# Kernel optimization log

Hardware: AMD Instinct MI355X
Metric: run time of the kernel (lower is better)

## Reference

```python
import jax
import jax.numpy as jnp
from jax import lax


D_MODEL = 1024
BATCH = 2
SEQ = 8192
DEPTH = 2

N_A_LAYERS = DEPTH // 2
N_B_LAYERS = DEPTH - N_A_LAYERS
Q_BLOCK = 128
NEG_INF = -1e30
NORM_EPS = 1e-6

NSA_HEADS = 16
NSA_GROUPS = 4
NSA_HPG = NSA_HEADS // NSA_GROUPS
NSA_DH = 64
CMP_BLOCK = 32
CMP_STRIDE = 16
CMP_HIDDEN = 256
SLC_BLOCK = 64
SLC_TOP = 16
WINDOW = 512
FORCE_SCORE = 1e4
NSA_IN_WIDTH = NSA_HEADS * NSA_DH + 6 * NSA_GROUPS * NSA_DH + 3 * NSA_HEADS

MLA_HEADS = 8
QK_NOPE = 128
QK_ROPE = 64
MLA_V = 128
Q_LORA = 384
KV_LORA = 256
ROPE_THETA = 10000.0

FFN_HIDDEN = -(-8 * D_MODEL // (3 * 256)) * 256


def rms_norm(x, g):
    xf = x.astype(jnp.float32)
    y = xf * lax.rsqrt(jnp.mean(xf * xf, axis=-1, keepdims=True) + NORM_EPS)
    return (y * g.astype(jnp.float32)).astype(x.dtype)


def masked_softmax(s, mask):
    p = jax.nn.softmax(jnp.where(mask, s, NEG_INF), axis=-1)
    return jnp.where(mask, p, 0.0)


def alibi_slopes(n):
    return 2.0 ** (-8.0 * jnp.arange(1, n + 1, dtype=jnp.float32) / n)


def rope_tables(T):
    inv = ROPE_THETA ** (-jnp.arange(0, QK_ROPE, 2, dtype=jnp.float32) / QK_ROPE)
    ang = jnp.arange(T, dtype=jnp.float32)[:, None] * inv[None, :]
    return jnp.cos(ang), jnp.sin(ang)


def apply_rope(x, cos, sin):
    c = cos[None, :, None, :].astype(x.dtype)
    s = sin[None, :, None, :].astype(x.dtype)
    x1, x2 = jnp.split(x, 2, axis=-1)
    return jnp.concatenate([x1 * c - x2 * s, x1 * s + x2 * c], axis=-1)


def swiglu(h, w_gate_up, w_down):
    gate, up = jnp.split(h @ w_gate_up, 2, axis=-1)
    return (jax.nn.silu(gate) * up) @ w_down


_gather_bg = jax.vmap(jax.vmap(lambda src, idx: src[idx]))


def nsa_mixer(h, w_in, q_norm, kcmp_norm, kslc_norm, kwin_norm, pos_k, pos_v,
              k_w1, k_b1, k_w2, v_w1, v_b1, v_w2, w_out):
    B, T, _ = h.shape
    G, HG, DH = NSA_GROUPS, NSA_HPG, NSA_DH
    f32 = jnp.float32
    qw, kvw = NSA_HEADS * DH, G * DH
    cuts = [qw + i * kvw for i in range(7)]
    parts = jnp.split(h @ w_in, cuts, axis=-1)
    q = rms_norm(parts[0].reshape(B, T, G, HG, DH), q_norm)
    kc, vc, ksl, vsl, kw, vw = [a.reshape(B, T, G, DH) for a in parts[1:7]]
    gates = jax.nn.sigmoid(parts[7].astype(f32)).astype(h.dtype).reshape(B, T, G, HG, 3)

    n_cmp = (T - CMP_BLOCK) // CMP_STRIDE + 1
    cmp_j = jnp.arange(n_cmp)
    cmp_idx = cmp_j[:, None] * CMP_STRIDE + jnp.arange(CMP_BLOCK)[None, :]

    def compress(a, pe, w1, b1, w2):
        blk = a[:, cmp_idx] + pe[:, None, :].astype(a.dtype)
        blk = jnp.swapaxes(blk, 2, 3).reshape(B, n_cmp, G, CMP_BLOCK * DH)
        return jax.nn.gelu(blk @ w1 + b1) @ w2

    k_cmp = rms_norm(compress(kc, pos_k, k_w1, k_b1, k_w2), kcmp_norm)
    v_cmp = compress(vc, pos_v, v_w1, v_b1, v_w2)
    k_sel_src = jnp.swapaxes(rms_norm(ksl, kslc_norm), 1, 2)
    v_sel_src = jnp.swapaxes(vsl, 1, 2)
    pad = ((0, 0), (WINDOW, 0), (0, 0), (0, 0))
    kw_pad = jnp.pad(rms_norm(kw, kwin_norm), pad)
    vw_pad = jnp.pad(vw, pad)

    slopes = alibi_slopes(NSA_HEADS).reshape(G, HG)[:, :, None, None]
    scale = DH ** -0.5
    n_slc = T // SLC_BLOCK
    n_top = min(SLC_TOP, n_slc)
    n_sel = n_top * SLC_BLOCK
    cmp_end = cmp_j * CMP_STRIDE + CMP_BLOCK - 1
    cmp_mid = (cmp_j * CMP_STRIDE).astype(f32) + 0.5 * (CMP_BLOCK - 1)
    slc_i = jnp.arange(n_slc)
    overlap = ((cmp_j[:, None] * CMP_STRIDE <= slc_i[None, :] * SLC_BLOCK + SLC_BLOCK - 1)
               & (cmp_end[:, None] >= slc_i[None, :] * SLC_BLOCK)).astype(f32)
    win_off = jnp.arange(WINDOW + Q_BLOCK)
    in_blk = jnp.arange(SLC_BLOCK)

    def block(s0):
        t = s0 + jnp.arange(Q_BLOCK)
        tf = t.astype(f32)
        qb = lax.dynamic_slice_in_dim(q, s0, Q_BLOCK, axis=1)
        gb = lax.dynamic_slice_in_dim(gates, s0, Q_BLOCK, axis=1)
        s_c = (jnp.einsum('bqghd,bjgd->bghqj', qb, k_cmp).astype(f32) * scale
               - slopes * (tf[:, None] - cmp_mid[None, :]))
        p_c = masked_softmax(s_c, cmp_end[None, :] <= t[:, None])
        o_c = jnp.einsum('bghqj,bjgd->bqghd', p_c.astype(v_cmp.dtype), v_cmp)
        imp = jnp.einsum('bghqj,ji->bgqi', p_c, overlap)
        cur = (t // SLC_BLOCK)[:, None]
        valid = slc_i[None, :] * SLC_BLOCK <= t[:, None]
        forced = (slc_i[None, :] == 0) | (slc_i[None, :] == cur) | (slc_i[None, :] == cur - 1)
        score = jnp.where(valid, imp + jnp.where(forced, FORCE_SCORE, 0.0), -1.0)
        _, top = lax.top_k(score, n_top)
        sel_pos = (top[..., None] * SLC_BLOCK + in_blk).reshape(B, G, Q_BLOCK * n_sel)
        k_s = _gather_bg(k_sel_src, sel_pos).reshape(B, G, Q_BLOCK, n_sel, DH)
        v_s = _gather_bg(v_sel_src, sel_pos).reshape(B, G, Q_BLOCK, n_sel, DH)
        sel_pos = sel_pos.reshape(B, G, 1, Q_BLOCK, n_sel)
        s_s = (jnp.einsum('bqghd,bgqnd->bghqn', qb, k_s).astype(f32) * scale
               - slopes * (tf[:, None] - sel_pos.astype(f32)))
        p_s = masked_softmax(s_s, sel_pos <= t[:, None])
        o_s = jnp.einsum('bghqn,bgqnd->bqghd', p_s.astype(v_s.dtype), v_s)
        k_w = lax.dynamic_slice_in_dim(kw_pad, s0, WINDOW + Q_BLOCK, axis=1)
        v_w = lax.dynamic_slice_in_dim(vw_pad, s0, WINDOW + Q_BLOCK, axis=1)
        kpos = s0 - WINDOW + win_off
        dist = t[:, None] - kpos[None, :]
        s_w = (jnp.einsum('bqghd,bkgd->bghqk', qb, k_w).astype(f32) * scale
               - slopes * dist.astype(f32))
        p_w = masked_softmax(s_w, (dist >= 0) & (dist < WINDOW) & (kpos[None, :] >= 0))
        o_w = jnp.einsum('bghqk,bkgd->bqghd', p_w.astype(v_w.dtype), v_w)
        o = gb[..., 0:1] * o_c + gb[..., 1:2] * o_s + gb[..., 2:3] * o_w
        return o.reshape(B, Q_BLOCK, NSA_HEADS * DH)

    starts = jnp.arange(T // Q_BLOCK, dtype=jnp.int32) * Q_BLOCK
    o = jnp.swapaxes(lax.map(block, starts), 0, 1).reshape(B, T, NSA_HEADS * DH)
    return o @ w_out


def shared_mla_kv(x, kv_norm, kv_w_a, kv_c_norm, kv_w_b, kv_k_norm, cos, sin):
    B, T, _ = x.shape
    kv_a = rms_norm(x, kv_norm) @ kv_w_a
    c_kv = rms_norm(kv_a[..., :KV_LORA], kv_c_norm)
    k_pe = kv_a[..., KV_LORA:]
    kv = (c_kv @ kv_w_b).reshape(B, T, MLA_HEADS, QK_NOPE + MLA_V)
    k = jnp.concatenate([kv[..., :QK_NOPE],
                         jnp.broadcast_to(k_pe[:, :, None, :], (B, T, MLA_HEADS, QK_ROPE))], axis=-1)
    k = rms_norm(k, kv_k_norm)
    k = jnp.concatenate([k[..., :QK_NOPE], apply_rope(k[..., QK_NOPE:], cos, sin)], axis=-1)
    return k, kv[..., QK_NOPE:]


def mla_mixer(h, k, v, w_q_a, q_a_norm, w_q_b, q_norm, w_out, cos, sin):
    B, T, _ = h.shape
    q = (rms_norm(h @ w_q_a, q_a_norm) @ w_q_b).reshape(B, T, MLA_HEADS, QK_NOPE + QK_ROPE)
    q = rms_norm(q, q_norm)
    q = jnp.concatenate([q[..., :QK_NOPE], apply_rope(q[..., QK_NOPE:], cos, sin)], axis=-1)
    scale = (QK_NOPE + QK_ROPE) ** -0.5
    kpos = jnp.arange(T)

    def block(s0):
        t = s0 + jnp.arange(Q_BLOCK)
        qb = lax.dynamic_slice_in_dim(q, s0, Q_BLOCK, axis=1)
        s = jnp.einsum('bqhd,bkhd->bhqk', qb, k).astype(jnp.float32) * scale
        p = masked_softmax(s, kpos[None, :] <= t[:, None])
        o = jnp.einsum('bhqk,bkhd->bqhd', p.astype(v.dtype), v)
        return o.reshape(B, Q_BLOCK, MLA_HEADS * MLA_V)

    starts = jnp.arange(T // Q_BLOCK, dtype=jnp.int32) * Q_BLOCK
    o = jnp.swapaxes(lax.map(block, starts), 0, 1).reshape(B, T, MLA_HEADS * MLA_V)
    return o @ w_out


def setup_inputs(seed: int = 0) -> dict:
    key = jax.random.key(seed)
    ks = iter(jax.random.split(key, 32))
    f32 = jnp.float32

    def w(shape, fan_in):
        return jax.random.normal(next(ks), shape, f32) * (fan_in ** -0.5)

    def gain(shape):
        return 1.0 + 0.02 * jax.random.normal(next(ks), shape, f32)

    def small(shape, s):
        return s * jax.random.normal(next(ks), shape, f32)

    NA, NB, D = N_A_LAYERS, N_B_LAYERS, D_MODEL
    flat = CMP_BLOCK * NSA_DH
    return {
        'x': jax.random.normal(next(ks), (BATCH, SEQ, D), f32),
        'a_attn_norm': gain((NA, D)),
        'a_w_in': w((NA, D, NSA_IN_WIDTH), D),
        'a_q_norm': gain((NA, NSA_DH)),
        'a_kcmp_norm': gain((NA, NSA_DH)),
        'a_kslc_norm': gain((NA, NSA_DH)),
        'a_kwin_norm': gain((NA, NSA_DH)),
        'a_cmp_pos_k': small((NA, CMP_BLOCK, NSA_DH), 0.02),
        'a_cmp_pos_v': small((NA, CMP_BLOCK, NSA_DH), 0.02),
        'a_cmp_k_w1': w((NA, flat, CMP_HIDDEN), flat),
        'a_cmp_k_b1': small((NA, CMP_HIDDEN), 0.01),
        'a_cmp_k_w2': w((NA, CMP_HIDDEN, NSA_DH), CMP_HIDDEN),
        'a_cmp_v_w1': w((NA, flat, CMP_HIDDEN), flat),
        'a_cmp_v_b1': small((NA, CMP_HIDDEN), 0.01),
        'a_cmp_v_w2': w((NA, CMP_HIDDEN, NSA_DH), CMP_HIDDEN),
        'a_w_out': w((NA, NSA_HEADS * NSA_DH, D), NSA_HEADS * NSA_DH),
        'kv_norm': gain((D,)),
        'kv_w_a': w((D, KV_LORA + QK_ROPE), D),
        'kv_c_norm': gain((KV_LORA,)),
        'kv_w_b': w((KV_LORA, MLA_HEADS * (QK_NOPE + MLA_V)), KV_LORA),
        'kv_k_norm': gain((QK_NOPE + QK_ROPE,)),
        'b_attn_norm': gain((NB, D)),
        'b_w_q_a': w((NB, D, Q_LORA), D),
        'b_q_a_norm': gain((NB, Q_LORA)),
        'b_w_q_b': w((NB, Q_LORA, MLA_HEADS * (QK_NOPE + QK_ROPE)), Q_LORA),
        'b_q_norm': gain((NB, QK_NOPE + QK_ROPE)),
        'b_w_out': w((NB, MLA_HEADS * MLA_V, D), MLA_HEADS * MLA_V),
        'ffn_norm': gain((DEPTH, D)),
        'ffn_w_gate_up': w((DEPTH, D, 2 * FFN_HIDDEN), D),
        'ffn_w_down': w((DEPTH, FFN_HIDDEN, D), FFN_HIDDEN),
    }


def reference(x, a_attn_norm, a_w_in, a_q_norm, a_kcmp_norm, a_kslc_norm, a_kwin_norm,
              a_cmp_pos_k, a_cmp_pos_v, a_cmp_k_w1, a_cmp_k_b1, a_cmp_k_w2,
              a_cmp_v_w1, a_cmp_v_b1, a_cmp_v_w2, a_w_out,
              kv_norm, kv_w_a, kv_c_norm, kv_w_b, kv_k_norm,
              b_attn_norm, b_w_q_a, b_q_a_norm, b_w_q_b, b_q_norm, b_w_out,
              ffn_norm, ffn_w_gate_up, ffn_w_down):
    T = x.shape[1]
    cos, sin = rope_tables(T)
    shared_k = None
    shared_v = None
    for layer in range(DEPTH):
        if layer < N_A_LAYERS:
            i = layer
            x = x + nsa_mixer(rms_norm(x, a_attn_norm[i]), a_w_in[i], a_q_norm[i],
                              a_kcmp_norm[i], a_kslc_norm[i], a_kwin_norm[i],
                              a_cmp_pos_k[i], a_cmp_pos_v[i],
                              a_cmp_k_w1[i], a_cmp_k_b1[i], a_cmp_k_w2[i],
# ... rest of the reference not shown
```

## Files before the change

kernel.hip:

```cpp
#include <hip/hip_runtime.h>
#include <hip/hip_cooperative_groups.h>
#include <stdint.h>
#include <string.h>
#include <stdio.h>
namespace cg = cooperative_groups;

#ifndef COOP
#define COOP 1
#endif

typedef unsigned short bf16_t;
typedef short bf16x8 __attribute__((ext_vector_type(8)));
typedef float f32x4 __attribute__((ext_vector_type(4)));
typedef unsigned u32x4 __attribute__((ext_vector_type(4)));
typedef unsigned u32x2 __attribute__((ext_vector_type(2)));
typedef unsigned long long u64;
#define DEV __device__ __forceinline__

constexpr int T = 8192, M = 16384;
constexpr float EPS = 1e-6f;
constexpr float LOG2E = 1.4426950408889634f;
constexpr float QSCALE_NSA = 0.125f * LOG2E;
constexpr float QSCALE_MLA = 0.07216878364870322f * LOG2E;

// ... 151 lines not shown
#pragma unroll 8
        for (int k = kl; k < 2048; k += 16) a += pe[k] * w1[(size_t)k * 256 + col];
        a += __shfl_xor(a, 16); a += __shfl_xor(a, 32);
        float* red = (float*)smem;
        __syncthreads();
        if ((tid & 63) < 16) red[(tid >> 6) * 16 + (tid & 15)] = a;
        __syncthreads();
        if (tid < 16) ((float*)(p.ws + OFF_B1))[which * 256 + col] = b1[col] + ((red[tid] + red[16 + tid]) + (red[32 + tid] + red[48 + tid]));
        __syncthreads();
    }
    {
        const float* x = p.in[IN_X];
        bf16_t* xb = (bf16_t*)(p.ws + OFF_XB);
        float* ss = (float*)(p.ws + OFF_SS);
        const int lane = tid & 63;
        for (int row = (blockIdx.x * 4 + (tid >> 6)) * 2; row < M; row += gridDim.x * 8) {
            float4 v[2][4];
#pragma unroll
            for (int r = 0; r < 2; ++r)
#pragma unroll
                for (int i = 0; i < 4; ++i) v[r][i] = *(const float4*)(x + (size_t)(row + r) * 1024 + i * 256 + lane * 4);
#pragma unroll
            for (int r = 0; r < 2; ++r) {
                float s_ = 0.f;
#pragma unroll
                for (int i = 0; i < 4; ++i) {
                    s_ += v[r][i].x * v[r][i].x + v[r][i].y * v[r][i].y + v[r][i].z * v[r][i].z + v[r][i].w * v[r][i].w;
                    st_bf16x4(xb + (size_t)(row + r) * XBLD + i * 256 + lane * 4, (f32x4){v[r][i].x, v[r][i].y, v[r][i].z, v[r][i].w});
                }
                s_ = wave_sum(s_);
                if (lane == 0) ss[row + r] = s_;
            }
        }
        for (int i = blockIdx.x * 256 + tid; i < 5 * M; i += gridDim.x * 256) ss[M + i] = 0.f;
    }
}

#define LAS __attribute__((address_space(3)))
#define RAW_BARRIER() do { asm volatile("s_waitcnt lgkmcnt(0)" ::: "memory"); __builtin_amdgcn_s_barrier(); asm volatile("" ::: "memory"); } while (0)
DEV void glds16_asm(const void* gsrc, unsigned lds_dst) {
    asm volatile("s_mov_b32 m0, %1\n\ts_nop 0\n\tglobal_load_lds_dwordx4 %0, off" :: "v"(gsrc), "s"(lds_dst) : "m0", "memory");
}


struct RowLin { long lda; DEV long operator()(int r) const { return (long)r * lda; } };
struct RowCmp { int colbase; DEV long operator()(int r) const { const int bg = r >> 9; int j = r & 511; if (j > 510) j = 510;
    return ((long)((bg >> 2) * T + 16 * j)) * 2048 + colbase + (bg & 3) * 64; } };

DEV void glds16_s(const void* sbase, unsigned voff, unsigned lds_dst) {
    asm volatile("s_mov_b32 m0, %2\n\ts_nop 0\n\tglobal_load_lds_dwordx4 %0, %1" :: "v"(voff), "s"(sbase), "s"(lds_dst) : "m0", "memory");
}

template <class RowMap, class Epi>
DEV void gemm_tile(const RowMap& rm, const bf16_t* __restrict__ A, long a_kstep, const bf16_t* __restrict__ Bt, int K, int tm, int tn, const Epi& epi, unsigned char* smem, int ldb_over = 0) {
    const int tid = threadIdx.x, lane = tid & 63, w = tid >> 6, wm = w >> 1, wn = w & 1, fr = lane & 15, fq = lane >> 4;
    const bf16_t* As = (const bf16_t*)smem;
    const size_t ldb_ = ldb_over ? (size_t)ldb_over : (size_t)K + 64;
    unsigned aoff[4], boff[4];
#pragma unroll
    for (int i = 0; i < 4; ++i) {
        const int row = 8 * (4 * w + i) + (lane >> 3), c = (lane & 7) ^ ((4 * i + (lane >> 4)) & 7);
        aoff[i] = (unsigned)((rm(tm * 128 + row) + c * 8) * 2);
        boff[i] = (unsigned)(((size_t)(tn * 128 + row) * ldb_ + c * 8) * 2);
    }
    const unsigned lds_u = (unsigned)(unsigned long long)(LAS unsigned char*)smem + (unsigned)(4 * w) * 1024u;
    unsigned la[2][4];
#pragma unroll
    for (int b_ = 0; b_ < 2; ++b_)
#pragma unroll
        for (int i = 0; i < 4; ++i) la[b_][i] = (unsigned)__builtin_amdgcn_readfirstlane((int)(lds_u + (unsigned)b_ * 32768u + (unsigned)i * 1024u));
#define GEMM_ISSUE(kt_, buf_) do { const bf16_t* ab_ = A + (long)(kt_) * a_kstep; const bf16_t* bb_ = Bt + (long)(kt_) * 64; \
        _Pragma("unroll") for (int i_ = 0; i_ < 4; ++i_) { glds16_s(ab_, aoff[i_], la[buf_][i_]); glds16_s(bb_, boff[i_], la[buf_][i_] + 16384u); } } while (0)
#define GEMM_ISSUE1(kt_, buf_, i_) do { glds16_s(A + (long)(kt_) * a_kstep, aoff[i_], la[buf_][i_]); glds16_s(Bt + (long)(kt_) * 64, boff[i_], la[buf_][i_] + 16384u); } while (0)
    f32x4 acc[4][4];
#pragma unroll
    for (int a = 0; a < 4; ++a)
#pragma unroll
        for (int b = 0; b < 4; ++b) acc[a][b] = (f32x4){0.f, 0.f, 0.f, 0.f};
    const int nk = K >> 6;
    const int fsw = (fr >> 1) & 7;
    __syncthreads();
    GEMM_ISSUE(0, 0);
    for (int kt = 0; kt < nk; ++kt) {
        asm volatile("s_waitcnt vmcnt(0)" ::: "memory");
        RAW_BARRIER();
        const bool nxt = kt + 1 < nk;
        const int bo = (kt & 1) * 16384;
#pragma unroll
        for (int ks = 0; ks < 2; ++ks) {
            bf16x8 af[4], bfr[4];
#pragma unroll
            for (int i = 0; i < 4; ++i) { af[i] = *(const bf16x8*)(As + bo + (wm * 64 + i * 16 + fr) * 64 + (((ks * 4 + fq) ^ fsw) * 8)); bfr[i] = *(const bf16x8*)(As + bo + 8192 + (wn * 64 + i * 16 + fr) * 64 + (((ks * 4 + fq) ^ fsw) * 8)); }
#pragma unroll
            for (int mi = 0; mi < 4; ++mi) {
#pragma unroll
                for (int ni = 0; ni < 4; ++ni) acc[mi][ni] = mfma16(bfr[ni], af[mi], acc[mi][ni]);
                if (ks == 0 && nxt) { if (kt & 1) GEMM_ISSUE1(kt + 1, 0, mi); else GEMM_ISSUE1(kt + 1, 1, mi); }
            }
        }
    }
#undef GEMM_ISSUE
#undef GEMM_ISSUE1
    epi(acc, tm * 128 + wm * 64, tn * 128 + wn * 64, fr, fq);
}

template <class Epi>
DEV void gemm_tile_big(long lda, const bf16_t* __restrict__ A, const bf16_t* __restrict__ Bt, int K, int tm, int tn, const Epi& epi, unsigned char* smem) {
    bf16_t* As = (bf16_t*)smem; bf16_t* Bs = As + 256 * 64;
    const int tid = threadIdx.x, lane = tid & 63, w = tid >> 6, wm = w >> 1, wn = w & 1, fr = lane & 15, fq = lane >> 4;
    const int c0_ = (tid & 7) * 8;
// ... 69 lines not shown
struct EpiInProj {
    const float* ss0; const float* qn; const float* kslcn; const float* kwinn; bf16_t* proj; bf16_t* vslt; bf16_t* vwt; float* gates; unsigned char* smem;
    DEV void operator()(f32x4 (&acc)[4][4], int row0, int col0, int fr, int fq) const {
        const int cb = col0 >> 6;
        if (cb >= 41) return;
#pragma unroll
        for (int mi = 0; mi < 4; ++mi) {
            const float rstd = rsqrtf(ss0[row0 + mi * 16 + fr] * (1.f / 1024.f) + EPS);
#pragma unroll
            for (int ni = 0; ni < 4; ++ni) acc[mi][ni] *= rstd;
        }
        const bool isq = cb < 16, isksl = (cb >= 24 && cb < 28), iskw = (cb >= 32 && cb < 36);
        if (isq || isksl || iskw) {
            const int dstcol = isq ? cb * 64 : (isksl ? 1536 + (cb - 24) * 64 : 1792 + (cb - 32) * 64);
            const float extra = isq ? QSCALE_NSA : 1.f;
#pragma unroll
            for (int mi = 0; mi < 4; ++mi) {
                float ss = 0.f;
#pragma unroll
                for (int ni = 0; ni < 4; ++ni) { const f32x4 v = acc[mi][ni]; ss += v[0] * v[0] + v[1] * v[1] + v[2] * v[2] + v[3] * v[3]; }
                ss = quad_sum(ss);
                const float r2 = rsqrtf(ss * (1.f / 64.f) + EPS) * extra;
                const long row = row0 + mi * 16 + fr;
#pragma unroll
                for (int ni = 0; ni < 4; ++ni) {
                    const f32x4 gq = *(const f32x4*)(qn + ni * 16 + fq * 4), gs = *(const f32x4*)(kslcn + ni * 16 + fq * 4), gw = *(const f32x4*)(kwinn + ni * 16 + fq * 4);
                    const f32x4 g4 = isq ? gq : (isksl ? gs : gw);
                    st_bf16x4(proj + row * 2048 + dstcol + ni * 16 + fq * 4, acc[mi][ni] * r2 * g4);
                }
            }
        } else if ((cb >= 16 && cb < 24)) {
            const int dstcol = 1024 + (cb - 16) * 64;
#pragma unroll
            for (int mi = 0; mi < 4; ++mi) { const long row = row0 + mi * 16 + fr;
#pragma unroll
                for (int ni = 0; ni < 4; ++ni) st_bf16x4(proj + row * 2048 + dstcol + ni * 16 + fq * 4, acc[mi][ni]); }
        } else if ((cb >= 28 && cb < 32) || (cb >= 36 && cb < 40)) {
            bf16_t* dst = cb < 32 ? vslt : vwt; const int g = cb < 32 ? cb - 28 : cb - 36;
            const int b = row0 >> 13, t0 = row0 & (T - 1);
            const float one4[4] = {1.f, 1.f, 1.f, 1.f};
            store_vt_tile(acc, one4, dst + ((long)((b * 4 + g) * 64)) * T + t0, T, smem, fr, fq);
        } else if (cb == 40) {
#pragma unroll
            for (int mi = 0; mi < 4; ++mi) { const long row = row0 + mi * 16 + fr;
#pragma unroll
                for (int ni = 0; ni < 3; ++ni) { f32x4 v = acc[mi][ni];
#pragma unroll
                    for (int r = 0; r < 4; ++r) v[r] = sigmoidf_(v[r]);
                    *(f32x4*)(gates + row * 48 + ni * 16 + fq * 4) = v; } }
        }
    }
};

struct EpiCmp1P {
    float* part;
    DEV void operator()(f32x4 (&acc)[4][4], int row0, int col0, int fr, int fq) const {
#pragma unroll
        for (int mi = 0; mi < 4; ++mi)
#pragma unroll
            for (int ni = 0; ni < 4; ++ni) *(f32x4*)(part + (long)(row0 + mi * 16 + fr) * 256 + col0 + ni * 16 + fq * 4) = acc[mi][ni];
    }
};

struct EpiCmp1 {
    const float* b1; bf16_t* hid;
    DEV void operator()(f32x4 (&acc)[4][4], int row0, int col0, int fr, int fq) const {
#pragma unroll
        for (int ni = 0; ni < 4; ++ni) { const f32x4 bv = *(const f32x4*)(b1 + col0 + ni * 16 + fq * 4);
#pragma unroll
            for (int mi = 0; mi < 4; ++mi) { f32x4 v = acc[mi][ni] + bv;
#pragma unroll
                for (int r = 0; r < 4; ++r) { const float x = v[r]; const float u = 0.7978845608028654f * (x + 0.044715f * x * x * x); v[r] = x * sigmoidf_(2.f * u); }
                st_bf16x4(hid + (long)(row0 + mi * 16 + fr) * 256 + col0 + ni * 16 + fq * 4, v); } }
    }
};

struct EpiCmp2 {
    int which; const float* gain; bf16_t* kcmp; bf16_t* vcmpt;
    DEV void operator()(f32x4 (&acc)[4][4], int row0, int col0, int fr, int fq) const {
        if (col0 != 0) return;
        if (which == 0) {
#pragma unroll
            for (int mi = 0; mi < 4; ++mi) {
                float ss = 0.f;
#pragma unroll
                for (int ni = 0; ni < 4; ++ni) { const f32x4 v = acc[mi][ni]; ss += v[0] * v[0] + v[1] * v[1] + v[2] * v[2] + v[3] * v[3]; }
                ss = quad_sum(ss);
                const float r2 = rsqrtf(ss * (1.f / 64.f) + EPS);
                const long row = row0 + mi * 16 + fr;
#pragma unroll
                for (int ni = 0; ni < 4; ++ni) { const f32x4 g4 = *(const f32x4*)(gain + ni * 16 + fq * 4); st_bf16x4(kcmp + row * 64 + ni * 16 + fq * 4, acc[mi][ni] * r2 * g4); }
            }
        } else {
#pragma unroll
            for (int mi = 0; mi < 4; ++mi) { const int row = row0 + mi * 16 + fr, bg = row >> 9, j = row & 511;
#pragma unroll
                for (int ni = 0; ni < 4; ++ni)
#pragma unroll
                    for (int r = 0; r < 4; ++r) vcmpt[((long)(bg * 64 + ni * 16 + fq * 4 + r)) * 512 + j] = f2bf(acc[mi][ni][r]); }
        }
    }
};

struct EpiResid {
    const float* base; float* out; bf16_t* xb; float* ssn;
    DEV void operator()(f32x4 (&acc)[4][4], int row0, int col0, int fr, int fq) const {
#pragma unroll
        for (int mi = 0; mi < 4; ++mi) {
            const long row = row0 + mi * 16 + fr; float ss = 0.f;
#pragma unroll
            for (int ni = 0; ni < 4; ++ni) {
                const long off = row * 1024 + col0 + ni * 16 + fq * 4;
                const f32x4 v = *(const f32x4*)(base + off) + acc[mi][ni];
                *(f32x4*)(out + off) = v;
                if (ssn) { st_bf16x4(xb + row * XBLD + col0 + ni * 16 + fq * 4, v); ss += v[0] * v[0] + v[1] * v[1] + v[2] * v[2] + v[3] * v[3]; }
            }
// ... 49 lines not shown
        for (int mi = 0; mi < 4; ++mi) rstd[mi] = rsqrtf(ssc[row0 + mi * 16 + fr] * (1.f / 256.f) + EPS);
        if (sub < 2) {
#pragma unroll
            for (int mi = 0; mi < 4; ++mi)
#pragma unroll
                for (int ni = 0; ni < 4; ++ni) st_bf16x4(kbuf + (long)(row0 + mi * 16 + fr) * 1536 + h * 192 + sub * 64 + ni * 16 + fq * 4, acc[mi][ni] * rstd[mi]);
        } else {
            const int b = row0 >> 13, t0 = row0 & (T - 1);
            store_vt_tile(acc, rstd, vt + ((long)((b * 8 + h) * 128 + (sub - 2) * 64)) * T + t0, T, smem, fr, fq);
        }
    }
};

struct EpiQb {
    const float* ssq; bf16_t* qbuf;
    DEV void operator()(f32x4 (&acc)[4][4], int row0, int col0, int fr, int fq) const {
#pragma unroll
        for (int mi = 0; mi < 4; ++mi) {
            const long row = row0 + mi * 16 + fr;
            const float rstd = rsqrtf(ssq[row] * (1.f / 384.f) + EPS);
#pragma unroll
            for (int ni = 0; ni < 4; ++ni) st_bf16x4(qbuf + row * 1536 + col0 + ni * 16 + fq * 4, acc[mi][ni] * rstd);
        }
    }
};


template <int MODE, bool MASK>
DEV void nsa_compute(const LAS unsigned char* Ks, const LAS unsigned char* Vs, int tt, const bf16x8 (&qf)[2], int t, const f32x4 (&bias)[4], float dl, bool selbit,
                     float& l, float invl, f32x4 (&O)[4], f32x4& lacc, float* IA, float& carry, int tokl, int fr, int fq) {
    const int fsw = (fr >> 1) & 7;
    f32x4 s[4];
#pragma unroll
    for (int k16 = 0; k16 < 4; ++k16) {
        s[k16] = bias[k16];
#pragma unroll
        for (int ks = 0; ks < 2; ++ks) { const bf16x8 kf = *(const LAS bf16x8*)(Ks + (k16 * 16 + fr) * 128 + (((ks * 4 + fq) ^ fsw) * 16)); s[k16] = mfma16(kf, qf[ks], s[k16]); }
    }
    if (MASK) {
#pragma unroll
        for (int k16 = 0; k16 < 4; ++k16)
#pragma unroll
            for (int r = 0; r < 4; ++r) {
                const int e = tt * 64 + k16 * 16 + fq * 4 + r;
                bool valid;
                if (MODE <= 1) valid = (16 * e + 31 <= t);
                else if (MODE == 2) valid = (e <= t);
                else valid = (e <= t) && (t - e < 512);
                s[k16][r] = valid ? s[k16][r] : -INFINITY;
            }
    }
    float sh = dl;
    if (MODE == 2) sh = selbit ? dl : -INFINITY;
    if (MODE == 0) {
        float ps = 0.f;
#pragma unroll
        for (int k16 = 0; k16 < 4; ++k16)
#pragma unroll
            for (int r = 0; r < 4; ++r) ps += fexp2(s[k16][r] + sh);
        l += ps;
        return;
    }
    {
        float ps = 0.f;
#pragma unroll
        for (int k16 = 0; k16 < 4; ++k16)
#pragma unroll
            for (int r = 0; r < 4; ++r) s[k16][r] = fexp2(s[k16][r] + sh);
        (void)ps;
    }
    if (MODE == 1) {
#pragma unroll
        for (int k16 = 0; k16 < 4; ++k16) s[k16] *= invl;
        const int lane = fq * 16 + fr;
#pragma unroll
        for (int k16 = 0; k16 < 4; ++k16) {
            f32x4 v = s[k16];
#pragma unroll
            for (int r = 0; r < 4; ++r) { DPP_ADD(v[r], 0xB1); DPP_ADD(v[r], 0x4E); }
            const float y = __shfl(v[3], (lane + 48) & 63);
            const float prev = fq > 0 ? y : carry;
            carry = y;
            if ((fr & 3) == 0) IA[tokl * 132 + tt * 16 + k16 * 4 + fq] = ((v[0] + v[1]) + (v[2] + v[3])) + prev;
        }
    }
#pragma unroll
    for (int ks2 = 0; ks2 < 2; ++ks2) {
        u32x4 pu;
        pu.x = pk_bf16(s[2 * ks2][0], s[2 * ks2][1]); pu.y = pk_bf16(s[2 * ks2][2], s[2 * ks2][3]);
        pu.z = pk_bf16(s[2 * ks2 + 1][0], s[2 * ks2 + 1][1]); pu.w = pk_bf16(s[2 * ks2 + 1][2], s[2 * ks2 + 1][3]);
        const bf16x8 pb = __builtin_bit_cast(bf16x8, pu);
        if (MODE >= 2) { u32x4 ou; ou.x = 0x3F803F80u; ou.y = 0x3F803F80u; ou.z = 0x3F803F80u; ou.w = 0x3F803F80u; lacc = mfma16(__builtin_bit_cast(bf16x8, ou), pb, lacc); }
#pragma unroll
        for (int dt = 0; dt < 4; ++dt) {
            const LAS unsigned char* vr = Vs + (dt * 16 + fr) * 128 + (fq & 1) * 8;
            const u32x2 v0 = *(const LAS u32x2*)(vr + (((ks2 * 4 + (fq >> 1)) ^ fsw) * 16));
            const u32x2 v1 = *(const LAS u32x2*)(vr + (((ks2 * 4 + (fq >> 1) + 2) ^ fsw) * 16));
            u32x4 vv; vv.x = v0.x; vv.y = v0.y; vv.z = v1.x; vv.w = v1.y;
            O[dt] = mfma16(__builtin_bit_cast(bf16x8, vv), pb, O[dt]);
        }
    }
}

DEV int take_bit_hi(u64& lo, u64& hi) {
    const bool usehi = hi != 0ull;
    const u64 v = usehi ? hi : lo;
    if (v == 0ull) return -1;
    const int b = 63 - __builtin_clzll(v);
    const u64 nv = v & ~(1ull << b);
    hi = usehi ? nv : hi; lo = usehi ? lo : nv;
    return b + (usehi ? 64 : 0);
}
template <int MODE> DEV int take_tile(u64& lo, u64& hi) { if (MODE >= 2) return take_bit_hi(lo, hi); else return take_bit(lo, hi); }

template <int MODE>
DEV void nsa_branch(u64 mlo, u64 mhi, u64 wlo, u64 whi, const bf16_t* kbase, long ktstride, long krs, const bf16_t* vbase, long vrs,
                    LAS unsigned char* ring, const bf16x8 (&qf)[2], int t, int s0, const f32x4 (&bias)[4], float slope2, float cadj, u64 tm0, u64 tm1,
                    float& l, float invl, f32x4 (&O)[4], f32x4& lacc, float* IA, int tokl, int fr, int fq, int abl = 0) {
    const int tid = threadIdx.x, lane = tid & 63, w = tid >> 6;
    const int t0 = take_tile<MODE>(mlo, mhi);
    if (t0 < 0) return;
    unsigned koff[2], voff[2];
#pragma unroll
    for (int j = 0; j < 2; ++j) { const int row = 8 * (w * 2 + j) + (lane >> 3), c = (lane & 7) ^ (((lane >> 4) + 4 * j) & 7); koff[j] = (unsigned)(((long)row * krs + c * 8) * 2); voff[j] = (unsigned)(((long)row * vrs + c * 8) * 2); }
    const unsigned ring_u = (unsigned)(unsigned long long)ring + (unsigned)(w * 2) * 1024u;
#define NSA_ISSUE(tt_, slot_) do { const bf16_t* kb_ = kbase + (long)(tt_) * ktstride; const bf16_t* vb_ = vbase + (long)(tt_) * 64; \
        _Pragma("unroll") for (int j_ = 0; j_ < 2; ++j_) { \
            const unsigned la_ = (unsigned)__builtin_amdgcn_readfirstlane((int)(ring_u + (unsigned)(slot_) * 16384u + (unsigned)j_ * 1024u)); \
            glds16_s(kb_, koff[j_], la_); glds16_s(vb_, voff[j_], la_ + 8192u); } } while (0)
    const int t1 = take_tile<MODE>(mlo, mhi);
    NSA_ISSUE(t0, 0);
    if (t1 >= 0) NSA_ISSUE(t1, 1);
    int cur = t0, nxt = t1, slot = 0;
    float carry = 0.f;
    while (true) {
        const int nn = (nxt >= 0) ? take_tile<MODE>(mlo, mhi) : -1;
        if (nxt >= 0) asm volatile("s_waitcnt vmcnt(4)" ::: "memory"); else asm volatile("s_waitcnt vmcnt(0)" ::: "memory");
        RAW_BARRIER();
        if (nn >= 0) NSA_ISSUE(nn, (slot == 0 ? 2 : slot - 1));
        const bool wact = (((cur < 64 ? wlo : whi) >> (cur & 63)) & 1ull) != 0ull;
        if (wact && !(abl & 16)) {
            const bool selbit = (((cur < 64 ? tm0 : tm1) >> (cur & 63)) & 1ull) != 0ull;
            bool needmask; float dl;
            if (MODE <= 1) { needmask = 16 * (64 * cur + 63) + 31 > s0; dl = slope2 * (float)(1024 * cur - s0) + cadj; }
            else if (MODE == 2) { needmask = 64 * cur + 63 > s0; dl = slope2 * (float)(64 * cur - s0) + cadj; }
            else { needmask = (64 * cur + 63 > s0) || (64 * cur < s0 + 15 - 511); dl = slope2 * (float)(64 * cur - s0) + cadj; }
            if (needmask) nsa_compute<MODE, true>(ring + slot * 16384, ring + slot * 16384 + 8192, cur, qf, t, bias, dl, selbit, l, invl, O, lacc, IA, carry, tokl, fr, fq);
            else nsa_compute<MODE, false>(ring + slot * 16384, ring + slot * 16384 + 8192, cur, qf, t, bias, dl, selbit, l, invl, O, lacc, IA, carry, tokl, fr, fq);
        }
        if (nxt < 0) break;
        cur = nxt; nxt = nn; slot = (slot == 2 ? 0 : slot + 1);
    }
    RAW_BARRIER();
#undef NSA_ISSUE
}

DEV void nsa_item(const Params& p, unsigned char* smem, int bg, int s0, float Cc, float Cs, float cadj_w) {
    LAS unsigned char* ring = (LAS unsigned char*)smem;
    float* IA = (float*)(smem + 49152);
    u64* SELM = (u64*)(smem + 49152 + 16 * 132 * 4);
    const bf16_t* proj = (const bf16_t*)(p.ws + OFF_PROJ);
    const bf16_t* kcmp = (const bf16_t*)(p.ws + OFF_KCMP); const bf16_t* vcmpt = (const bf16_t*)(p.ws + OFF_VCMPT);
    const bf16_t* vslt = (const bf16_t*)(p.ws + OFF_VSLT); const bf16_t* vwt = (const bf16_t*)(p.ws + OFF_VWT);
    const float* gates = (const float*)(p.ws + OFF_GATES);
    bf16_t* obuf = (bf16_t*)(p.ws + OFF_OBUF);
    const int b = bg >> 2, g = bg & 3;
    const int tid = threadIdx.x, lane = tid & 63, w = tid >> 6, fr = lane & 15, fq = lane >> 4;
    const int tokl = w * 4 + (fr >> 2), t = s0 + tokl, head = g * 4 + (fr & 3);
    const float slope2 = exp2f(-0.5f * (float)(head + 1)) * LOG2E;
    const long row = (long)b * T + t;
    bf16x8 qf[2];
#pragma unroll
    for (int ks = 0; ks < 2; ++ks) qf[ks] = *(const bf16x8*)(proj + row * 2048 + head * 64 + ks * 32 + fq * 8);
    f32x4 bias[4];
#pragma unroll
    for (int k16 = 0; k16 < 4; ++k16)
#pragma unroll
        for (int r = 0; r < 4; ++r) bias[k16][r] = slope2 * ((float)(16 * (k16 * 16 + fq * 4 + r)) + 15.5f - (float)tokl) - Cc;
    float g0 = gates[row * 48 + head * 3 + 0], g1 = gates[row * 48 + head * 3 + 1], g2 = gates[row * 48 + head * 3 + 2];
    asm volatile("" : "+v"(qf[0]), "+v"(qf[1]), "+v"(g0), "+v"(g1), "+v"(g2));
    for (int i = tid; i < 16 * 132; i += 256) IA[i] = 0.f;
    __syncthreads();
    const u64 FULL = ~0ull;
    const int nc = ((s0 >> 4) + 63) >> 6;
    const u64 clo = nc ? ((1ull << nc) - 1ull) : 0ull;
    float l = 0.f;
    f32x4 O[4], lacc = (f32x4){0.f, 0.f, 0.f, 0.f};
#pragma unroll
    for (int dt = 0; dt < 4; ++dt) O[dt] = (f32x4){0.f, 0.f, 0.f, 0.f};
    const bf16_t* kcb = kcmp + (long)bg * 512 * 64; const bf16_t* vcb = vcmpt + (long)bg * 64 * 512;
    if (!(p.abl & 1)) {
    nsa_branch<0>(clo, 0ull, FULL, FULL, kcb, 64 * 64, 64, vcb, 512, ring, qf, t, s0, bias, slope2, 0.f, 0ull, 0ull, l, 0.f, O, lacc, IA, tokl, fr, fq);
    l = quad_sum(l);
    float invl_c = l > 0.f ? 1.f / l : 0.f;
    nsa_branch<1>(clo, 0ull, FULL, FULL, kcb, 64 * 64, 64, vcb, 512, ring, qf, t, s0, bias, slope2, 0.f, 0ull, 0ull, l, invl_c, O, lacc, IA, tokl, fr, fq);
    }
    f32x4 outacc[4];
#pragma unroll
    for (int dt = 0; dt < 4; ++dt) outacc[dt] = O[dt] * g0;
    __syncthreads();
    if (!(p.abl & 2)) {
#pragma unroll
    for (int k = 0; k < 4; ++k) {
        const int tk = w * 4 + k, tt_ = s0 + tk, curb = tt_ >> 6;
#pragma unroll
        for (int hh = 0; hh < 2; ++hh) {
            const int blk = lane + 64 * hh;
            const float imp = IA[tk * 132 + blk];
            const bool valid = blk <= curb, forced = (blk == 0) || (blk == curb) || (blk == curb - 1);
            IA[tk * 132 + blk] = valid ? imp + (forced ? 1e4f : 0.f) : -1.f;
        }
    }
    __syncthreads();
    {
        unsigned ka[4], kb[4], th[4];
#pragma unroll
        for (int k = 0; k < 4; ++k) {
            const int tk = w * 4 + k;
            const float a = IA[tk * 132 + lane], bsc = IA[tk * 132 + lane + 64];
            ka[k] = a >= 0.f ? __float_as_uint(a) + 1u : 0u; kb[k] = bsc >= 0.f ? __float_as_uint(bsc) + 1u : 0u; th[k] = 0u;
        }
#pragma unroll 1
        for (int bit = 30; bit >= 0; --bit) {
#pragma unroll
            for (int k = 0; k < 4; ++k) {
                const unsigned cand = th[k] | (1u << bit);
                const int c = __builtin_popcountll(__ballot(ka[k] >= cand)) + __builtin_popcountll(__ballot(kb[k] >= cand));
                th[k] = c >= 16 ? cand : th[k];
            }
        }
#pragma unroll
        for (int k = 0; k < 4; ++k) {
            const int tk = w * 4 + k;
            u64 m0, m1;
            if (th[k] == 0u) { m0 = __ballot(ka[k] > 0u); m1 = __ballot(kb[k] > 0u); }
            else {
                m0 = __ballot(ka[k] > th[k]); m1 = __ballot(kb[k] > th[k]);
                u64 e0 = __ballot(ka[k] == th[k]), e1 = __ballot(kb[k] == th[k]);
                int need = 16 - (__builtin_popcountll(m0) + __builtin_popcountll(m1));
                while (need > 0 && (e0 | e1)) {
                    if (e0) { const u64 bt = e0 & (0ull - e0); m0 |= bt; e0 ^= bt; } else { const u64 bt = e1 & (0ull - e1); m1 |= bt; e1 ^= bt; }
                    --need;
                }
            }
            if (lane == 0) { SELM[tk * 2 + 0] = m0; SELM[tk * 2 + 1] = m1; }
        }
    }
// ... 267 lines not shown
#pragma unroll
        for (unsigned j = 0; j < 16; ++j) { const unsigned c = xb_ld(&bar[XB_XCNT(j)]); sum += c; cnt += (c > 0u) ? 1u : 0u; mine = (j == x) ? c : mine; }
        if (sum == G) break;
        __builtin_amdgcn_s_sleep(1);
        if ((++sp & 255u) == 0u) { if (xb_ld(&bar[XB_TMO])) break; if (sp > XB_SPIN_CAP) { atomicAdd(&bar[XB_TMO], 1u); break; } }
    }
    nloc = mine > 0u ? mine : 1u; nx = cnt > 0u ? cnt : 1u;
}
DEV void xcd_barrier(const XcdBarrier& b) {
    asm volatile("s_waitcnt vmcnt(0)" ::: "memory");
    __syncthreads();
    if (threadIdx.x == 0) {
        unsigned* bar = b.bar;
        __builtin_amdgcn_s_waitcnt(0);
        unsigned nloc = b.st[0], nx = b.st[1];
        if (nloc == 0u) { xcd_barrier_complete(bar, b.x, nloc, nx); b.st[0] = nloc; b.st[1] = nx; }
        const unsigned old = xb_add(&bar[XB_XSUB(b.x)], 1u);
        const unsigned gen = old / nloc;
        if (old + 1u == (gen + 1u) * nloc) {
            __builtin_amdgcn_fence(__ATOMIC_RELEASE, "agent");
            asm volatile("s_waitcnt vmcnt(0)" ::: "memory");
            const unsigned og = xb_add(&bar[XB_TOP], 1u);
            const unsigned tg = og / nx;
            if (og + 1u == (tg + 1u) * nx) xb_add(&bar[XB_TOPGEN], 1u);
            else XB_SPIN(xb_ld(&bar[XB_TOPGEN]) == tg, bar);
            __builtin_amdgcn_fence(__ATOMIC_ACQUIRE, "agent");
            xb_add(&bar[XB_XGEN(b.x)], 1u);
            asm volatile("s_waitcnt vmcnt(0)" ::: "memory");
        } else {
            XB_SPIN(xb_ld(&bar[XB_XGEN(b.x)]) == gen, bar);
            __builtin_amdgcn_fence(__ATOMIC_ACQUIRE, "agent");
            asm volatile("s_waitcnt vmcnt(0)" ::: "memory");
        }
    }
    __syncthreads();
}

constexpr int N_PHASES = 15;

DEV void run_phase(const Params& p, int ph, unsigned char* smem) {
    unsigned char* ws = p.ws;
    float* SS = (float*)(ws + OFF_SS);
    const int G = gridDim.x, bid = blockIdx.x;
#ifdef PHASE_MASK
    if (!((PHASE_MASK >> ph) & 1)) return;
#endif
    switch (ph) {
    case 0: phase_prologue(p, smem); break;
    case 1: {
        EpiInProj e{SS, p.in[IN_A_Q_NORM], p.in[IN_A_KSLC_NORM], p.in[IN_A_KWIN_NORM], (bf16_t*)(ws + OFF_PROJ), (bf16_t*)(ws + OFF_VSLT), (bf16_t*)(ws + OFF_VWT), (float*)(ws + OFF_GATES), smem};
        for (int tl = bid; tl < 128 * 21; tl += G) gemm_tile(RowLin{XBLD}, (const bf16_t*)(ws + OFF_XB), 64, (const bf16_t*)(ws + OFF_WT_IN), 1024, tl / 21, tl % 21, e, smem);
    } break;
    case 2: {
        if (G == 512) {
            trans_range(p, NJOBS_L0, 13, 256, (float*)smem);
            for (int tl = bid; tl < 256; tl += G) {
                const int ks = tl & 1, which = (tl >> 1) >> 6, r = (tl >> 1) & 63;
                EpiCmp1P e{(float*)(ws + OFF_OBUF) + (size_t)(ks * 2 + which) * 4096 * 256};
                gemm_tile(RowCmp{which ? 1280 : 1024}, (const bf16_t*)(ws + OFF_PROJ) + (long)ks * 16 * 2048, 2048,
                          (const bf16_t*)(ws + (which ? OFF_WT_C1V : OFF_WT_C1K)) + ks * 1024, 1024, r >> 1, r & 1, e, smem, 2048 + 64);
            }
        } else {
            trans_range(p, NJOBS_L0, p.njobs, 0, (float*)smem);
            for (int tl = bid; tl < 128; tl += G) {
                const int which = tl >> 6, r = tl & 63;
                EpiCmp1 e{(const float*)(ws + OFF_B1) + which * 256, (bf16_t*)(ws + OFF_HID) + (size_t)which * 4096 * 256};
                gemm_tile(RowCmp{which ? 1280 : 1024}, (const bf16_t*)(ws + OFF_PROJ), 2048, (const bf16_t*)(ws + (which ? OFF_WT_C1V : OFF_WT_C1K)), 2048, r >> 1, r & 1, e, smem);
            }
        }
    } break;
    case 3: {
        if (G == 512) trans_range(p, 13, p.njobs, 64, (float*)smem);
        for (int tl = bid; tl < 64; tl += G) {
            const int which = tl >> 5, r = tl & 31;
            bf16_t* hid = (bf16_t*)(ws + OFF_HID) + (size_t)which * 4096 * 256;
            if (G == 512) {
                const float* p0 = (const float*)(ws + OFF_OBUF) + (size_t)which * 4096 * 256;
                const float* p1 = p0 + (size_t)2 * 4096 * 256;
                const float* b1 = (const float*)(ws + OFF_B1) + which * 256;
                const int c4 = (threadIdx.x & 63) * 4;
                const f32x4 bv = *(const f32x4*)(b1 + c4);
                for (int i = 0; i < 32; ++i) {
                    const long off = (long)(r * 128 + (threadIdx.x >> 6) + 4 * i) * 256 + c4;
                    f32x4 v = *(const f32x4*)(p0 + off) + *(const f32x4*)(p1 + off) + bv;
#pragma unroll
                    for (int q = 0; q < 4; ++q) { const float x = v[q]; const float u = 0.7978845608028654f * (x + 0.044715f * x * x * x); v[q] = x * sigmoidf_(2.f * u); }
                    st_bf16x4(hid + off, v);
                }
                asm volatile("s_waitcnt vmcnt(0)" ::: "memory");
                __syncthreads();
            }
            EpiCmp2 e{which, p.in[IN_A_KCMP_NORM], (bf16_t*)(ws + OFF_KCMP), (bf16_t*)(ws + OFF_VCMPT)};
            gemm_tile(RowLin{256}, hid, 64, (const bf16_t*)(ws + (which ? OFF_WT_C2V : OFF_WT_C2K)), 256, r, 0, e, smem);
        }
    } break;
    case 4: phase_nsa(p, smem); break;
    case 5: case 12: {
        const bool l0 = ph == 5;
        EpiResid e{l0 ? p.in[IN_X] : p.out, p.out, (bf16_t*)(ws + OFF_XB), SS + (l0 ? 1 : 3) * M};
        const bf16_t* wt = (const bf16_t*)(ws + (l0 ? OFF_WT_OUT0 : OFF_WT_OUT1));
        for (int tl = bid; tl < 128 * 8; tl += G) gemm_tile(RowLin{OBLD}, (const bf16_t*)(ws + OFF_OBUF), 64, wt, 1024, tl >> 3, tl & 7, e, smem);
    } break;
    case 6: case 13: {
        const bool l0 = ph == 6;
        EpiGateUp e{SS + (l0 ? 1 : 3) * M, (bf16_t*)(ws + OFF_HBUF)};
        const bf16_t* wt = (const bf16_t*)(ws + (l0 ? OFF_WT_GU0 : OFF_WT_GU1));
        for (int tl = bid; tl < 128 * 44; tl += G) gemm_tile(RowLin{XBLD}, (const bf16_t*)(ws + OFF_XB), 64, wt, 1024, tl / 44, tl % 44, e, smem);
    } break;
    case 7: case 14: {
        const bool l0 = ph == 7;
        EpiResid e{p.out, p.out, (bf16_t*)(ws + OFF_XB), l0 ? SS + 2 * M : (float*)nullptr};
        const bf16_t* wt = (const bf16_t*)(ws + (l0 ? OFF_WT_DN0 : OFF_WT_DN1));
        for (int tl = bid; tl < 128 * 8; tl += G) gemm_tile(RowLin{2816}, (const bf16_t*)(ws + OFF_HBUF), 64, wt, 2816, tl >> 3, tl & 7, e, smem);
    } break;
    case 8: {
        EpiKvqa e{SS + 2 * M, (bf16_t*)(ws + OFF_KVA), SS + 4 * M, SS + 5 * M};
        for (int tl = bid; tl < 128 * 6; tl += G) gemm_tile(RowLin{XBLD}, (const bf16_t*)(ws + OFF_XB), 64, (const bf16_t*)(ws + OFF_WT_KVQA), 1024, tl / 6, tl % 6, e, smem);
    } break;
    case 9: {
        EpiKvb ek{SS + 4 * M, (bf16_t*)(ws + OFF_K), (bf16_t*)(ws + OFF_VT), smem};
        EpiQb eq{SS + 5 * M, (bf16_t*)(ws + OFF_Q)};
        for (int tl = bid; tl < 128 * 16 + 128 * 12; tl += G) {
            if (tl < 2048) gemm_tile(RowLin{768}, (const bf16_t*)(ws + OFF_KVA), 64, (const bf16_t*)(ws + OFF_WT_KVB), 256, tl >> 4, tl & 15, ek, smem);
            else { const int u = tl - 2048; gemm_tile(RowLin{768}, (const bf16_t*)(ws + OFF_KVA) + 320, 64, (const bf16_t*)(ws + OFF_WT_QB), 384, u / 12, u % 12, eq, smem); }
        }
    } break;
    case 10: phase_finish(p); break;
    case 11: phase_mla(p, smem); break;
    default: break;
    }
}

__global__ void __launch_bounds__(256, 2) fwd_kernel(Params p) {
    __shared__ __attribute__((aligned(16))) unsigned char smem[65536];
#if COOP
    cg::grid_group grid = cg::this_grid();
    __shared__ uint4 xb_words;
    if (threadIdx.x == 0) xb_words = make_uint4(0u, 0u, 0u, 0u);
    __syncthreads();
    const XcdBarrier xb = xcd_barrier_post((unsigned*)(p.ws + OFF_BAR), (volatile LAS unsigned*)&xb_words);
    if (p.ph0 != 0) grid.sync();
    run_phase(p, 0, smem); xcd_barrier(xb);
    run_phase(p, 1, smem); xcd_barrier(xb);
    run_phase(p, 2, smem); xcd_barrier(xb);
    run_phase(p, 3, smem); xcd_barrier(xb);
    run_phase(p, 4, smem); xcd_barrier(xb);
// ... 71 lines not shown
```

Measured before the change: 2.036 ms.

## Drop split-K compression GEMM, skip V loads in NSA max pass, fold normalization into exp

Removes the split-K path for the first compression MLP GEMM (fp32 partials plus a separate reduce-and-GELU pass) and returns to a single full-K GEMM with a fused bias+GELU epilogue. The transpose job range is redistributed across phases 2 and 3. In the NSA compressed-attention first pass (MODE 0), V tiles are no longer loaded, and the waitcnt is adjusted to match. In MODE 1, the per-element multiply by 1/l is replaced by adding -log2(l) into the exp2 shift. The aim is to cut wasted memory traffic and instructions, at the cost of less parallelism in the compression GEMM.

```diff
diff --git a/kernel.hip b/kernel.hip
--- a/kernel.hip
+++ b/kernel.hip
@@ -227,10 +227,10 @@
 }
 
 template <class RowMap, class Epi>
-DEV void gemm_tile(const RowMap& rm, const bf16_t* __restrict__ A, long a_kstep, const bf16_t* __restrict__ Bt, int K, int tm, int tn, const Epi& epi, unsigned char* smem, int ldb_over = 0) {
+DEV void gemm_tile(const RowMap& rm, const bf16_t* __restrict__ A, long a_kstep, const bf16_t* __restrict__ Bt, int K, int tm, int tn, const Epi& epi, unsigned char* smem) {
     const int tid = threadIdx.x, lane = tid & 63, w = tid >> 6, wm = w >> 1, wn = w & 1, fr = lane & 15, fq = lane >> 4;
     const bf16_t* As = (const bf16_t*)smem;
-    const size_t ldb_ = ldb_over ? (size_t)ldb_over : (size_t)K + 64;
+    const size_t ldb_ = (size_t)K + 64;
     unsigned aoff[4], boff[4];
 #pragma unroll
     for (int i = 0; i < 4; ++i) {
@@ -406,16 +406,6 @@
     }
 };
 
-struct EpiCmp1P {
-    float* part;
-    DEV void operator()(f32x4 (&acc)[4][4], int row0, int col0, int fr, int fq) const {
-#pragma unroll
-        for (int mi = 0; mi < 4; ++mi)
-#pragma unroll
-            for (int ni = 0; ni < 4; ++ni) *(f32x4*)(part + (long)(row0 + mi * 16 + fr) * 256 + col0 + ni * 16 + fq * 4) = acc[mi][ni];
-    }
-};
-
 struct EpiCmp1 {
     const float* b1; bf16_t* hid;
     DEV void operator()(f32x4 (&acc)[4][4], int row0, int col0, int fr, int fq) const {
@@ -571,6 +561,7 @@
     }
     float sh = dl;
     if (MODE == 2) sh = selbit ? dl : -INFINITY;
+    if (MODE == 1) sh = dl + invl;
     if (MODE == 0) {
         float ps = 0.f;
 #pragma unroll
@@ -589,8 +580,6 @@
         (void)ps;
     }
     if (MODE == 1) {
-#pragma unroll
-        for (int k16 = 0; k16 < 4; ++k16) s[k16] *= invl;
         const int lane = fq * 16 + fr;
 #pragma unroll
         for (int k16 = 0; k16 < 4; ++k16) {
@@ -646,7 +635,7 @@
 #define NSA_ISSUE(tt_, slot_) do { const bf16_t* kb_ = kbase + (long)(tt_) * ktstride; const bf16_t* vb_ = vbase + (long)(tt_) * 64; \
         _Pragma("unroll") for (int j_ = 0; j_ < 2; ++j_) { \
             const unsigned la_ = (unsigned)__builtin_amdgcn_readfirstlane((int)(ring_u + (unsigned)(slot_) * 16384u + (unsigned)j_ * 1024u)); \
-            glds16_s(kb_, koff[j_], la_); glds16_s(vb_, voff[j_], la_ + 8192u); } } while (0)
+            glds16_s(kb_, koff[j_], la_); if (MODE != 0) glds16_s(vb_, voff[j_], la_ + 8192u); } } while (0)
     const int t1 = take_tile<MODE>(mlo, mhi);
     NSA_ISSUE(t0, 0);
     if (t1 >= 0) NSA_ISSUE(t1, 1);
@@ -654,7 +643,7 @@
     float carry = 0.f;
     while (true) {
         const int nn = (nxt >= 0) ? take_tile<MODE>(mlo, mhi) : -1;
-        if (nxt >= 0) asm volatile("s_waitcnt vmcnt(4)" ::: "memory"); else asm volatile("s_waitcnt vmcnt(0)" ::: "memory");
+        if (nxt >= 0) { if (MODE == 0) asm volatile("s_waitcnt vmcnt(2)" ::: "memory"); else asm volatile("s_waitcnt vmcnt(4)" ::: "memory"); } else asm volatile("s_waitcnt vmcnt(0)" ::: "memory");
         RAW_BARRIER();
         if (nn >= 0) NSA_ISSUE(nn, (slot == 0 ? 2 : slot - 1));
         const bool wact = (((cur < 64 ? wlo : whi) >> (cur & 63)) & 1ull) != 0ull;
@@ -711,7 +700,7 @@
     if (!(p.abl & 1)) {
     nsa_branch<0>(clo, 0ull, FULL, FULL, kcb, 64 * 64, 64, vcb, 512, ring, qf, t, s0, bias, slope2, 0.f, 0ull, 0ull, l, 0.f, O, lacc, IA, tokl, fr, fq);
     l = quad_sum(l);
-    float invl_c = l > 0.f ? 1.f / l : 0.f;
+    float invl_c = l > 0.f ? -__log2f(l) : -INFINITY;
     nsa_branch<1>(clo, 0ull, FULL, FULL, kcb, 64 * 64, 64, vcb, 512, ring, qf, t, s0, bias, slope2, 0.f, 0ull, 0ull, l, invl_c, O, lacc, IA, tokl, fr, fq);
     }
     f32x4 outacc[4];
@@ -1085,46 +1074,18 @@
         for (int tl = bid; tl < 128 * 21; tl += G) gemm_tile(RowLin{XBLD}, (const bf16_t*)(ws + OFF_XB), 64, (const bf16_t*)(ws + OFF_WT_IN), 1024, tl / 21, tl % 21, e, smem);
     } break;
     case 2: {
-        if (G == 512) {
-            trans_range(p, NJOBS_L0, 13, 256, (float*)smem);
-            for (int tl = bid; tl < 256; tl += G) {
-                const int ks = tl & 1, which = (tl >> 1) >> 6, r = (tl >> 1) & 63;
-                EpiCmp1P e{(float*)(ws + OFF_OBUF) + (size_t)(ks * 2 + which) * 4096 * 256};
-                gemm_tile(RowCmp{which ? 1280 : 1024}, (const bf16_t*)(ws + OFF_PROJ) + (long)ks * 16 * 2048, 2048,
-                          (const bf16_t*)(ws + (which ? OFF_WT_C1V : OFF_WT_C1K)) + ks * 1024, 1024, r >> 1, r & 1, e, smem, 2048 + 64);
-            }
-        } else {
-            trans_range(p, NJOBS_L0, p.njobs, 0, (float*)smem);
-            for (int tl = bid; tl < 128; tl += G) {
-                const int which = tl >> 6, r = tl & 63;
-                EpiCmp1 e{(const float*)(ws + OFF_B1) + which * 256, (bf16_t*)(ws + OFF_HID) + (size_t)which * 4096 * 256};
-                gemm_tile(RowCmp{which ? 1280 : 1024}, (const bf16_t*)(ws + OFF_PROJ), 2048, (const bf16_t*)(ws + (which ? OFF_WT_C1V : OFF_WT_C1K)), 2048, r >> 1, r & 1, e, smem);
-            }
+        trans_range(p, NJOBS_L0, p.njobs, G > 256 ? 128 : 0, (float*)smem);
+        for (int tl = bid; tl < 128; tl += G) {
+            const int which = tl >> 6, r = tl & 63;
+            EpiCmp1 e{(const float*)(ws + OFF_B1) + which * 256, (bf16_t*)(ws + OFF_HID) + (size_t)which * 4096 * 256};
+            gemm_tile(RowCmp{which ? 1280 : 1024}, (const bf16_t*)(ws + OFF_PROJ), 2048, (const bf16_t*)(ws + (which ? OFF_WT_C1V : OFF_WT_C1K)), 2048, r >> 1, r & 1, e, smem);
         }
     } break;
     case 3: {
-        if (G == 512) trans_range(p, 13, p.njobs, 64, (float*)smem);
         for (int tl = bid; tl < 64; tl += G) {
             const int which = tl >> 5, r = tl & 31;
-            bf16_t* hid = (bf16_t*)(ws + OFF_HID) + (size_t)which * 4096 * 256;
-            if (G == 512) {
-                const float* p0 = (const float*)(ws + OFF_OBUF) + (size_t)which * 4096 * 256;
-                const float* p1 = p0 + (size_t)2 * 4096 * 256;
-                const float* b1 = (const float*)(ws + OFF_B1) + which * 256;
-                const int c4 = (threadIdx.x & 63) * 4;
-                const f32x4 bv = *(const f32x4*)(b1 + c4);
-                for (int i = 0; i < 32; ++i) {
-                    const long off = (long)(r * 128 + (threadIdx.x >> 6) + 4 * i) * 256 + c4;
-                    f32x4 v = *(const f32x4*)(p0 + off) + *(const f32x4*)(p1 + off) + bv;
-#pragma unroll
-                    for (int q = 0; q < 4; ++q) { const float x = v[q]; const float u = 0.7978845608028654f * (x + 0.044715f * x * x * x); v[q] = x * sigmoidf_(2.f * u); }
-                    st_bf16x4(hid + off, v);
-                }
-                asm volatile("s_waitcnt vmcnt(0)" ::: "memory");
-                __syncthreads();
-            }
             EpiCmp2 e{which, p.in[IN_A_KCMP_NORM], (bf16_t*)(ws + OFF_KCMP), (bf16_t*)(ws + OFF_VCMPT)};
-            gemm_tile(RowLin{256}, hid, 64, (const bf16_t*)(ws + (which ? OFF_WT_C2V : OFF_WT_C2K)), 256, r, 0, e, smem);
+            gemm_tile(RowLin{256}, (const bf16_t*)(ws + OFF_HID) + (size_t)which * 4096 * 256, 64, (const bf16_t*)(ws + (which ? OFF_WT_C2V : OFF_WT_C2K)), 256, r, 0, e, smem);
         }
     } break;
     case 4: phase_nsa(p, smem); break;
```

Measured after the change: 2.018 ms. Within noise of the previous version (-0.9%).
